# Performance work log

Measured on AMD Instinct MI355X. Metric: run time of the kernel, lower is better.

Reference implementation:

```python
import jax, jax.numpy as jnp
from jax import lax
import numpy as np


D_MODEL = 1024
BATCH = 4
SEQ = 8192
DEPTH = 2
DEC_BATCH = 1
DEC_SEQ = 16384

GRID_W = 64
HEAD_DIM = 64
NA_HEADS = 8
NA_KH_MAX = 8
NA_KW = 16
MLA_HEADS = 8
MLA_Q_RANK = 384
MLA_KV_RANK = 256
MLA_NOPE = 64
MLA_ROPE = 32
MLA_V = 64
MLA_THETA = 10000.0
GQA_Q_HEADS = 16
GQA_KV_HEADS = 4
WINDOW = 128
ROPE_THETA = 500000.0
ROT_DIM = HEAD_DIM // 4
D_FF = 2816
CONV_W = 3
BLOCK_Q = 128
ALPHA = (2 * DEPTH) ** 0.25
BETA = (8 * DEPTH) ** -0.25
NORM_EPS = 1e-5
NA_WIDTH = NA_HEADS * HEAD_DIM
L0_IN = 3 * NA_WIDTH + MLA_Q_RANK + MLA_KV_RANK + MLA_ROPE
L1_IN = (GQA_Q_HEADS + 2 * GQA_KV_HEADS) * HEAD_DIM


def layer_norm(x, g, b):
    xf = x.astype(jnp.float32)
    mu = jnp.mean(xf, axis=-1, keepdims=True)
    xc = xf - mu
    var = jnp.mean(xc * xc, axis=-1, keepdims=True)
    y = xc * lax.rsqrt(var + NORM_EPS)
    return (y * g.astype(jnp.float32) + b.astype(jnp.float32)).astype(x.dtype)


def rms_norm(x, g):
    xf = x.astype(jnp.float32)
    y = xf * lax.rsqrt(jnp.mean(xf * xf, axis=-1, keepdims=True) + NORM_EPS)
    return (y * g.astype(jnp.float32)).astype(x.dtype)


def rope(x, theta, rot_dim):
    S = x.shape[1]
    half = rot_dim // 2
    inv = 1.0 / (theta ** (jnp.arange(0, rot_dim, 2, dtype=jnp.float32) / rot_dim))
    ang = jnp.arange(S, dtype=jnp.float32)[:, None] * inv[None, :]
    cos = jnp.cos(ang)[None, :, None, :]
    sin = jnp.sin(ang)[None, :, None, :]
    xr = x[..., :rot_dim].astype(jnp.float32)
    x1, x2 = xr[..., :half], xr[..., half:]
    rot = jnp.concatenate([x1 * cos - x2 * sin, x2 * cos + x1 * sin], axis=-1)
    return jnp.concatenate([rot.astype(x.dtype), x[..., rot_dim:]], axis=-1)


def neighbourhood_attention(q, k, v, rpb):
    B, S, H, dh = q.shape
    rows = S // GRID_W
    kh = min(NA_KH_MAX, rows)
    n = kh * NA_KW
    col = jnp.arange(GRID_W)
    cs = jnp.clip(col - NA_KW // 2, 0, GRID_W - NA_KW)
    key_cols = cs[:, None] + jnp.arange(NA_KW)[None, :]
    dc = jnp.broadcast_to((key_cols - col[:, None])[:, None, :], (GRID_W, kh, NA_KW))
    scale = dh ** -0.5

    def one_row(args):
        q_r, r = args
        rs = jnp.clip(r - kh // 2, 0, rows - kh)
        key_rows = rs + jnp.arange(kh)
        idx = (key_rows[None, :, None] * GRID_W + key_cols[:, None, :]).reshape(GRID_W, n)
        dr = jnp.broadcast_to((key_rows - r)[None, :, None], (GRID_W, kh, NA_KW))
        bias = rpb[:, dr + NA_KH_MAX - 1, dc + NA_KW - 1].reshape(H, GRID_W, n)
        k_g = k[:, idx]
        v_g = v[:, idx]
        s = jnp.einsum('bqhd,bqnhd->bhqn', q_r, k_g).astype(jnp.float32) * scale
        s = s + bias.astype(jnp.float32)[None]
        p = jax.nn.softmax(s, axis=-1).astype(v.dtype)
        return jnp.einsum('bhqn,bqnhd->bqhd', p, v_g)

    q_rows = q.reshape(B, rows, GRID_W, H, dh).transpose(1, 0, 2, 3, 4)
    out = lax.map(one_row, (q_rows, jnp.arange(rows)))
    return out.transpose(1, 0, 2, 3, 4).reshape(B, S, H * dh)


def mla_attention(q_nope, q_rope, k_nope, k_rope, v):
    B, S, H, _ = q_nope.shape
    nb = S // BLOCK_Q
    scale = (MLA_NOPE + MLA_ROPE) ** -0.5

    def blk(args):
        qn, qr = args
        s = jnp.einsum('bqhd,bkhd->bhqk', qn, k_nope) + jnp.einsum('bqhr,bkr->bhqk', qr, k_rope)
        p = jax.nn.softmax(s.astype(jnp.float32) * scale, axis=-1).astype(v.dtype)
        return jnp.einsum('bhqk,bkhd->bqhd', p, v)

    def to_blocks(t):
        return t.reshape(B, nb, BLOCK_Q, *t.shape[2:]).swapaxes(0, 1)

    out = lax.map(blk, (to_blocks(q_nope), to_blocks(q_rope)))
    return out.swapaxes(0, 1).reshape(B, S, H * MLA_V)


def window_gqa_sink(q, k, v, sinks):
    B, S, Hq, dh = q.shape
    Hkv = k.shape[2]
    G = Hq // Hkv
    nb = S // BLOCK_Q
    pad = ((0, 0), (BLOCK_Q, BLOCK_Q), (0, 0), (0, 0))
    kp = jnp.pad(k, pad).reshape(B, nb + 2, BLOCK_Q, Hkv, dh)
    vp = jnp.pad(v, pad).reshape(B, nb + 2, BLOCK_Q, Hkv, dh)
    kb = jnp.concatenate([kp[:, :-2], kp[:, 1:-1], kp[:, 2:]], axis=2)
    vb = jnp.concatenate([vp[:, :-2], vp[:, 1:-1], vp[:, 2:]], axis=2)
    qb = q.reshape(B, nb, BLOCK_Q, Hkv, G, dh)
    s = jnp.einsum('bnqkgd,bnjkd->bnkgqj', qb, kb).astype(jnp.float32) * (dh ** -0.5)
    blk = jnp.arange(nb)[:, None, None]
    qpos = blk * BLOCK_Q + jnp.arange(BLOCK_Q)[None, :, None]
    kpos = (blk - 1) * BLOCK_Q + jnp.arange(3 * BLOCK_Q)[None, None, :]
    valid = (jnp.abs(qpos - kpos) <= WINDOW) & (kpos >= 0) & (kpos < S)
    s = jnp.where(valid[None, :, None, None], s, -jnp.inf)
    sink = sinks.astype(jnp.float32).reshape(1, 1, Hkv, G, 1, 1)
    m = jnp.maximum(jnp.max(s, axis=-1, keepdims=True), sink)
    p = jnp.exp(s - m)
    p = (p / (jnp.sum(p, axis=-1, keepdims=True) + jnp.exp(sink - m))).astype(v.dtype)
    out = jnp.einsum('bnkgqj,bnjkd->bnqkgd', p, vb)
    return out.reshape(B, S, Hq * dh)


def even_layer(x, w_in, rpb, g_qn, w_q_up, g_kvn, w_kv_up, w_out, ln_g, ln_b):
    B, S, _ = x.shape
    h = x @ w_in
    sizes = [NA_WIDTH, NA_WIDTH, NA_WIDTH, MLA_Q_RANK, MLA_KV_RANK]
    splits = [int(c) for c in np.cumsum(sizes)]
    qa, ka, va, q_lat, kv_lat, k_r = jnp.split(h, splits, axis=-1)
    shp = (B, S, NA_HEADS, HEAD_DIM)
    a_out = neighbourhood_attention(qa.reshape(shp), ka.reshape(shp), va.reshape(shp), rpb)
    qm = (rms_norm(q_lat, g_qn) @ w_q_up).reshape(B, S, MLA_HEADS, MLA_NOPE + MLA_ROPE)
    q_nope = qm[..., :MLA_NOPE]
    q_rope = rope(qm[..., MLA_NOPE:], MLA_THETA, MLA_ROPE)
    kvm = (rms_norm(kv_lat, g_kvn) @ w_kv_up).reshape(B, S, MLA_HEADS, MLA_NOPE + MLA_V)
    k_nope, v_m = kvm[..., :MLA_NOPE], kvm[..., MLA_NOPE:]
    k_rope = rope(k_r[:, :, None, :], MLA_THETA, MLA_ROPE)[:, :, 0]
    b_out = mla_attention(q_nope, q_rope, k_nope, k_rope, v_m)
    mix = jnp.concatenate([a_out, b_out], axis=-1) @ w_out
    return layer_norm(ALPHA * x + mix, ln_g, ln_b)


def odd_layer(x, w_in, sinks, w_out, ln_g, ln_b):
    B, S, _ = x.shape
    h = x @ w_in
    qw = GQA_Q_HEADS * HEAD_DIM
    kw = GQA_KV_HEADS * HEAD_DIM
    q, k, v = jnp.split(h, [qw, qw + kw], axis=-1)
    q = rope(q.reshape(B, S, GQA_Q_HEADS, HEAD_DIM), ROPE_THETA, ROT_DIM)
    k = rope(k.reshape(B, S, GQA_KV_HEADS, HEAD_DIM), ROPE_THETA, ROT_DIM)
    v = v.reshape(B, S, GQA_KV_HEADS, HEAD_DIM)
    mix = window_gqa_sink(q, k, v, sinks) @ w_out
    return layer_norm(ALPHA * x + mix, ln_g, ln_b)


def channel_block(x, w_up, conv_w, conv_b, w_down, ln_g, ln_b):
    S = x.shape[1]
    h = x @ w_up
    hp = jnp.pad(h, ((0, 0), (CONV_W // 2, CONV_W // 2), (0, 0)))
    h = sum(hp[:, j:j + S] * conv_w[j] for j in range(CONV_W)) + conv_b
    gate, val = jnp.split(h, 2, axis=-1)
    y = (jax.nn.gelu(gate, approximate=False) * val) @ w_down
    return layer_norm(ALPHA * x + y, ln_g, ln_b)


def encoder(x, even_params, odd_params, ffn_params):
    for layer in range(DEPTH):
        if layer % 2 == 0:
            x = even_layer(x, *even_params)
        else:
            x = odd_layer(x, *odd_params)
        x = channel_block(x, *ffn_params[layer])
    return x


def setup_inputs(seed: int = 0) -> dict:
    key = jax.random.key(seed)
    ks = iter(jax.random.split(key, 40))

    def nrm(shape, scale):
        return jax.random.normal(next(ks), shape, jnp.float32) * scale

    def gain(n):
        return 1.0 + nrm((n,), 0.01)

    d = D_MODEL
    inp = {}
    inp['x_prompt'] = nrm((BATCH, SEQ, d), 1.0)
    inp['x_sample'] = nrm((DEC_BATCH, DEC_SEQ, d), 1.0)
    inp['l0_w_in'] = nrm((d, L0_IN), d ** -0.5)
    inp['l0_rpb'] = nrm((NA_HEADS, 2 * NA_KH_MAX - 1, 2 * NA_KW - 1), 0.1)
    inp['l0_g_q_norm'] = gain(MLA_Q_RANK)
    inp['l0_w_q_up'] = nrm((MLA_Q_RANK, MLA_HEADS * (MLA_NOPE + MLA_ROPE)), MLA_Q_RANK ** -0.5)
    inp['l0_g_kv_norm'] = gain(MLA_KV_RANK)
    inp['l0_w_kv_up'] = nrm((MLA_KV_RANK, MLA_HEADS * (MLA_NOPE + MLA_V)), MLA_KV_RANK ** -0.5)
    inp['l0_w_out'] = nrm((NA_WIDTH + MLA_HEADS * MLA_V, d), BETA * (NA_WIDTH + MLA_HEADS * MLA_V) ** -0.5)
    inp['l0_ln1_g'] = gain(d)
    inp['l0_ln1_b'] = nrm((d,), 0.01)
    inp['l0_ffn_w_up'] = nrm((d, 2 * D_FF), d ** -0.5)
    inp['l0_ffn_conv_w'] = nrm((CONV_W, 2 * D_FF), CONV_W ** -0.5)
    inp['l0_ffn_conv_b'] = nrm((2 * D_FF,), 0.01)
    inp['l0_ffn_w_down'] = nrm((D_FF, d), BETA * D_FF ** -0.5)
    inp['l0_ln2_g'] = gain(d)
    inp['l0_ln2_b'] = nrm((d,), 0.01)
    inp['l1_w_in'] = nrm((d, L1_IN), d ** -0.5)
    inp['l1_sinks'] = nrm((GQA_Q_HEADS,), 1.0)
    inp['l1_w_out'] = nrm((GQA_Q_HEADS * HEAD_DIM, d), BETA * (GQA_Q_HEADS * HEAD_DIM) ** -0.5)
    inp['l1_ln1_g'] = gain(d)
    inp['l1_ln1_b'] = nrm((d,), 0.01)
    inp['l1_ffn_w_up'] = nrm((d, 2 * D_FF), d ** -0.5)
    inp['l1_ffn_conv_w'] = nrm((CONV_W, 2 * D_FF), CONV_W ** -0.5)
    inp['l1_ffn_conv_b'] = nrm((2 * D_FF,), 0.01)
    inp['l1_ffn_w_down'] = nrm((D_FF, d), BETA * D_FF ** -0.5)
    inp['l1_ln2_g'] = gain(d)
    inp['l1_ln2_b'] = nrm((d,), 0.01)
    return inp


def reference(x_prompt, x_sample,
              l0_w_in, l0_rpb, l0_g_q_norm, l0_w_q_up, l0_g_kv_norm, l0_w_kv_up, l0_w_out,
              l0_ln1_g, l0_ln1_b, l0_ffn_w_up, l0_ffn_conv_w, l0_ffn_conv_b, l0_ffn_w_down,
              l0_ln2_g, l0_ln2_b,
              l1_w_in, l1_sinks, l1_w_out, l1_ln1_g, l1_ln1_b,
              l1_ffn_w_up, l1_ffn_conv_w, l1_ffn_conv_b, l1_ffn_w_down, l1_ln2_g, l1_ln2_b):
    even_params = (l0_w_in, l0_rpb, l0_g_q_norm, l0_w_q_up, l0_g_kv_norm, l0_w_kv_up,
                   l0_w_out, l0_ln1_g, l0_ln1_b)
    odd_params = (l1_w_in, l1_sinks, l1_w_out, l1_ln1_g, l1_ln1_b)
    ffn_params = [
        (l0_ffn_w_up, l0_ffn_conv_w, l0_ffn_conv_b, l0_ffn_w_down, l0_ln2_g, l0_ln2_b),
        (l1_ffn_w_up, l1_ffn_conv_w, l1_ffn_conv_b, l1_ffn_w_down, l1_ln2_g, l1_ln2_b),
    ]
    y_prompt = encoder(x_prompt, even_params, odd_params, ffn_params)
    y_sample = encoder(x_sample, even_params, odd_params, ffn_params)
    return (y_prompt, y_sample)
```

## Files before the change

### kernel.hip

```cpp
#include <hip/hip_runtime.h>
#include <hip/hip_cooperative_groups.h>
#include <cstdio>
namespace cg = cooperative_groups;

#ifndef PROBE_MASK
#define PROBE_MASK 0x0
#endif
#ifndef PROBE_SYNCS
#define PROBE_SYNCS 0
#endif
#ifndef MEGA
#define MEGA 1
#endif

typedef _Float16 hf;
typedef _Float16 h8 __attribute__((ext_vector_type(8)));
typedef _Float16 h4 __attribute__((ext_vector_type(4)));
typedef float f4 __attribute__((ext_vector_type(4)));
typedef float f16v __attribute__((ext_vector_type(16)));
#define MFMA32(a, b, c) __builtin_amdgcn_mfma_f32_32x32x16_f16((a), (b), (c), 0, 0, 0)
#define MFMA16(a, b, c) __builtin_amdgcn_mfma_f32_16x16x32_f16((a), (b), (c), 0, 0, 0)
#define DI __device__ __forceinline__
#define LAS __attribute__((address_space(3)))

constexpr int NT = 512;
constexpr int T = 49152;
constexpr int TP = 32768;
constexpr int DM = 1024;
constexpr int DFF = 2816;
constexpr float LOG2E = 1.4426950408889634f;
constexpr float ALPHA = 1.4142135623730951f;
constexpr float EPS = 1e-5f;
constexpr float NEG_BIG = -1e30f;

constexpr size_t SZ_WIN0 = (size_t)2304 * 1024 * 2, SZ_WQUP = (size_t)768 * 384 * 2, SZ_WKVUP = (size_t)1024 * 256 * 2,
                 SZ_WOUT = (size_t)1024 * 1024 * 2, SZ_WUP = (size_t)5632 * 1024 * 2, SZ_WDN = (size_t)1024 * 2816 * 2,
                 SZ_WIN1 = (size_t)1536 * 1024 * 2;
constexpr size_t OFF_WIN0 = 0, OFF_WQUP = OFF_WIN0 + SZ_WIN0, OFF_WKVUP = OFF_WQUP + SZ_WQUP, OFF_WOUT0 = OFF_WKVUP + SZ_WKVUP,
                 OFF_WUP0 = OFF_WOUT0 + SZ_WOUT, OFF_WDN0 = OFF_WUP0 + SZ_WUP, OFF_WIN1 = OFF_WDN0 + SZ_WDN, OFF_WOUT1 = OFF_WIN1 + SZ_WIN1,
                 OFF_WUP1 = OFF_WOUT1 + SZ_WOUT, OFF_WDN1 = OFF_WUP1 + SZ_WUP, OFF_ROPEM = OFF_WDN1 + SZ_WDN;
constexpr size_t SZ_ROPEM = (size_t)16384 * 16 * 4 * 2, SZ_ROPEG = (size_t)16384 * 8 * 4 * 2;
constexpr size_t OFF_ROPEG = OFF_ROPEM + SZ_ROPEM, OFF_SS = OFF_ROPEG + SZ_ROPEG, SZ_SS = (size_t)T * 8 * 4;
constexpr size_t OFF_R1 = OFF_SS + SZ_SS, SZ_R1 = (size_t)T * 1024 * 2;
constexpr size_t OFF_R2 = OFF_R1 + SZ_R1, SZ_R2 = (size_t)T * 1024 * 2;
constexpr size_t OFF_R3 = OFF_R2 + SZ_R2, SZ_R3 = (size_t)T * 2816 * 2;
constexpr size_t OFF_BAR = OFF_R3 + SZ_R3;
constexpr size_t WS_END = OFF_BAR + 16384;
constexpr size_t OFF_XH = OFF_R1, OFF_QM = OFF_R1;
constexpr size_t OFF_AO = OFF_R2, OFF_QL = OFF_R2, OFF_KVL = OFF_R2 + (size_t)T * 384 * 2;
constexpr size_t OFF_U = OFF_R3;
constexpr size_t OFF_QA = OFF_R3, OFF_KA = OFF_QA + (size_t)T * 512 * 2, OFF_VAT = OFF_KA + (size_t)T * 512 * 2, OFF_KN = OFF_VAT + (size_t)T * 512 * 2,
                 OFF_VMT = OFF_KN + (size_t)T * 512 * 2, OFF_KR = OFF_VMT + (size_t)T * 512 * 2;
constexpr size_t OFF_Q1 = OFF_R3, OFF_K1 = OFF_Q1 + (size_t)T * 1024 * 2, OFF_V1T = OFF_K1 + (size_t)T * 256 * 2;
static_assert(OFF_KR + (size_t)T * 32 * 2 <= WS_END, "L0 attention buffers overflow R3");
static_assert(OFF_V1T + (size_t)T * 256 * 2 <= WS_END, "L1 attention buffers overflow R3");

constexpr int CST = 132;
constexpr int LDS_BYTES = 256 * CST * 4;
constexpr int LDS_TOTAL = LDS_BYTES + 16;

struct Params {
    const float* in[28];
    float* out;
    char* ws;
};

DI void seq_of(int t, int& s0, int& L) { if (t < TP) { s0 = t & ~8191; L = 8192; } else { s0 = TP; L = 16384; } }
DI const float* xrow(const Params& p, int t) { return t < TP ? p.in[0] + (size_t)t * DM : p.in[1] + (size_t)(t - TP) * DM; }
DI h8 cvt8(f4 a, f4 b, float s) { h8 v; v[0] = (hf)(a[0] * s); v[1] = (hf)(a[1] * s); v[2] = (hf)(a[2] * s); v[3] = (hf)(a[3] * s); v[4] = (hf)(b[0] * s); v[5] = (hf)(b[1] * s); v[6] = (hf)(b[2] * s); v[7] = (hf)(b[3] * s); return v; }
DI int tid_opaque() { int t = threadIdx.x; asm volatile("" : "+v"(t)); return t; }
DI float wave_sum(float v) { v += __shfl_xor(v, 32); v += __shfl_xor(v, 16); v += __shfl_xor(v, 8); v += __shfl_xor(v, 4); v += __shfl_xor(v, 2); v += __shfl_xor(v, 1); return v; }

DI void prep_weight(const float* __restrict__ src, const float* __restrict__ g, hf* __restrict__ dst, int K, int Nsrc, int Npad, int mode, char* smem) {
    hf* tl = (hf*)smem;
    const int tid = tid_opaque(), nn = tid & 63, kq = tid >> 6, on = tid >> 3, oc = tid & 7;
    const int ntn = Npad >> 6, ntk = K >> 6;
    for (int tile = blockIdx.x; tile < ntn * ntk; tile += gridDim.x) {
        const int tn = tile % ntn, tk = tile / ntn, n0 = tn * 64, k0 = tk * 64;
        int c0 = n0;
        if (mode == 1) { const int t = n0 >> 7; c0 = (n0 & 64) ? (DFF + t * 64) : (t * 64); }
        const int col = c0 + nn;
        __syncthreads();
#pragma unroll
        for (int r = 0; r < 8; ++r) {
            const int kk = kq + 8 * r;
            float x = 0.f;
            if (col < Nsrc) { x = src[(size_t)(k0 + kk) * Nsrc + col]; if (g) x *= g[k0 + kk]; }
            tl[nn * 72 + kk] = (hf)x;
        }
        __syncthreads();
        *(h8*)(dst + (size_t)(n0 + on) * K + k0 + oc * 8) = *(const h8*)(tl + on * 72 + oc * 8);
    }
}

__device__ void phase_prep(const Params& p, char* smem) {
    const long gtid = (long)blockIdx.x * NT + tid_opaque(), gs = (long)gridDim.x * NT;
    char* ws = p.ws;
    prep_weight(p.in[2], nullptr, (hf*)(ws + OFF_WIN0), 1024, 2208, 2304, 0, smem);
    prep_weight(p.in[5], p.in[4], (hf*)(ws + OFF_WQUP), 384, 768, 768, 0, smem);
    prep_weight(p.in[7], p.in[6], (hf*)(ws + OFF_WKVUP), 256, 1024, 1024, 0, smem);
    prep_weight(p.in[8], nullptr, (hf*)(ws + OFF_WOUT0), 1024, 1024, 1024, 0, smem);
    prep_weight(p.in[11], nullptr, (hf*)(ws + OFF_WUP0), 1024, 5632, 5632, 1, smem);
    prep_weight(p.in[14], nullptr, (hf*)(ws + OFF_WDN0), 2816, 1024, 1024, 0, smem);
    prep_weight(p.in[17], nullptr, (hf*)(ws + OFF_WIN1), 1024, 1536, 1536, 0, smem);
    prep_weight(p.in[19], nullptr, (hf*)(ws + OFF_WOUT1), 1024, 1024, 1024, 0, smem);
    prep_weight(p.in[22], nullptr, (hf*)(ws + OFF_WUP1), 1024, 5632, 5632, 1, smem);
    prep_weight(p.in[25], nullptr, (hf*)(ws + OFF_WDN1), 2816, 1024, 1024, 0, smem);
    hf* xh = (hf*)(ws + OFF_XH);
    for (long idx = gtid; idx < (long)T * 128; idx += gs) {
        const int t = (int)(idx >> 7), c = (int)(idx & 127) * 8;
        const float* xr = xrow(p, t) + c;
        const f4 a = *(const f4*)xr, b = *(const f4*)(xr + 4);
        *(h8*)(xh + (size_t)t * DM + c) = cvt8(a, b, 1.f);
    }
    float* rm = (float*)(ws + OFF_ROPEM); float* rg = (float*)(ws + OFF_ROPEG);
    for (long idx = gtid; idx < 16384L * 24; idx += gs) {
        const int pos = (int)(idx / 24), i = (int)(idx % 24);
        double inv;
        if (i < 16) inv = exp2(-(double)i / 16.0 * 13.287712379549449);
        else inv = exp2(-(double)(i - 16) / 8.0 * 18.931568569324174);
        const float angf = (float)pos * (float)inv;
        const double ang = (double)angf;
        const float c = (float)cos(ang), s = (float)sin(ang);
        if (i < 16) { rm[(size_t)pos * 32 + i] = c; rm[(size_t)pos * 32 + 16 + i] = s; }
        else { rg[(size_t)pos * 16 + (i - 16)] = c; rg[(size_t)pos * 16 + 8 + (i - 16)] = s; }
    }
}

constexpr int HTB = 128 * 64 * 2;
DI int lds_byte(int r, int c) { const int st = (r >> 4) * 2 + (c >> 5), rr = r & 15, cc = c & 31, ob = rr * 64 + cc * 2; return st * 1024 + (ob ^ (((ob >> 9) & 1) << 5)); }
DI void stage_rc(int b, int& R, int& C) { const int st = b / 1024, sb = b % 1024, swz = sb ^ (((sb >> 9) & 1) << 5); R = (st >> 1) * 16 + swz / 64; C = (st & 1) * 32 + (swz % 64) / 2; }

DI void tile_coords(int L, int nM, int nN, int& pm, int& pn) {
    const int nwg = nM * nN;
    int wgid = L; { const int q = nwg / 8, r = nwg % 8, xcd = wgid % 8, off = wgid / 8; wgid = (xcd < r ? xcd * (q + 1) : r * (q + 1) + (xcd - r) * q) + off; }
    const int nig = 8 * nN, gid = wgid / nig, fm = gid * 8, gsz = (nM - fm) < 8 ? (nM - fm) : 8;
    pm = fm + ((wgid % nig) % gsz); pn = (wgid % nig) / gsz;
}

DI void gemm256(const hf* __restrict__ A, int lda, int arow0, const hf* __restrict__ Bt, int K, int bcol, LAS char* lds, f4 (&acc)[2][2][4][2]) {
    const int tid = tid_opaque(), wid = __builtin_amdgcn_readfirstlane(tid >> 6), lane = tid & 63, wr = wid >> 2, wc = wid & 3, fr = lane & 15, fq = lane >> 4;
    const int nt = K >> 6;
    unsigned offA[2], offB[2];
#pragma unroll
    for (int i = 0; i < 2; ++i) {
        int R, C; stage_rc(tid * 16 + i * 8192, R, C);
        offA[i] = (unsigned)(R * lda + C) * 2u;
        offB[i] = (unsigned)(R * K + C) * 2u;
    }
    const char* Ab = (const char*)(A + (long)arow0 * lda);
    const char* Bb = (const char*)(Bt + (long)bcol * K);
    const size_t hA = (size_t)128 * lda * 2, hB = (size_t)128 * K * 2;
    const unsigned ldsw = (unsigned)wid * 1024u;
    const int aoff = lds_byte(wr * 64 + fr, fq * 8), boff = lds_byte(wc * 32 + fr, fq * 8);
#define SA(b, h) (((b) * 2 + (h)) * HTB)
#define SB(b, h) ((4 + (b) * 2 + (h)) * HTB)
#define STAGE_A(b, h, kt) do { _Pragma("unroll") for (int _i = 0; _i < 2; ++_i) \
        __builtin_amdgcn_global_load_lds((const unsigned*)(Ab + (h) * hA + (size_t)(kt) * 128 + offA[_i]), (LAS unsigned*)(lds + SA(b, h) + ldsw + _i * 8192), 16, 0, 0); } while (0)
#define STAGE_B(b, h, kt) do { _Pragma("unroll") for (int _i = 0; _i < 2; ++_i) \
        __builtin_amdgcn_global_load_lds((const unsigned*)(Bb + (h) * hB + (size_t)(kt) * 128 + offB[_i]), (LAS unsigned*)(lds + SB(b, h) + ldsw + _i * 8192), 16, 0, 0); } while (0)
#define LDA(dst, b, h) do { _Pragma("unroll") for (int m = 0; m < 4; ++m) _Pragma("unroll") for (int k = 0; k < 2; ++k) dst[m][k] = *(const LAS h8*)(lds + SA(b, h) + aoff + m * 2048 + k * 1024); } while (0)
#define LDB(dst, b, h) do { _Pragma("unroll") for (int n = 0; n < 2; ++n) _Pragma("unroll") for (int k = 0; k < 2; ++k) dst[n][k] = *(const LAS h8*)(lds + SB(b, h) + boff + n * 2048 + k * 1024); } while (0)
#define MMA(ai, bj, At_, Bt_) do { __builtin_amdgcn_s_setprio(1); _Pragma("unroll") for (int m = 0; m < 4; ++m) _Pragma("unroll") for (int n = 0; n < 2; ++n) _Pragma("unroll") for (int k = 0; k < 2; ++k) \
        acc[ai][bj][m][n] = MFMA16(At_[m][k], Bt_[n][k], acc[ai][bj][m][n]); __builtin_amdgcn_s_setprio(0); } while (0)
#define WAIT_V(n) asm volatile("s_waitcnt vmcnt(" #n ")" ::: "memory")
#define WAIT_L(n) asm volatile("s_waitcnt lgkmcnt(" #n ")" ::: "memory")
#define BAR __builtin_amdgcn_s_barrier()
#define SCHED __builtin_amdgcn_sched_barrier(0)
#pragma unroll
    for (int a_ = 0; a_ < 2; ++a_)
#pragma unroll
        for (int b_ = 0; b_ < 2; ++b_)
#pragma unroll
            for (int m = 0; m < 4; ++m)
#pragma unroll
                for (int n = 0; n < 2; ++n) acc[a_][b_][m][n] = (f4){0.f, 0.f, 0.f, 0.f};
    h8 At[4][2], B0[2][2], B1[2][2];
    WAIT_V(0);
    __syncthreads();
    STAGE_B(0, 0, 0); STAGE_A(0, 0, 0);
    STAGE_B(0, 1, 0); STAGE_A(0, 1, 0);
    if (wr == 1) BAR;
    WAIT_V(4); BAR;
    STAGE_B(1, 0, 1); STAGE_A(1, 0, 1); STAGE_B(1, 1, 1);
    WAIT_V(6); BAR;
    for (int t = 0; t < nt - 2; t += 2) {
        LDB(B0, 0, 0); SCHED; LDA(At, 0, 0); STAGE_A(1, 1, t + 1);
        WAIT_L(8); BAR; WAIT_L(0); MMA(0, 0, At, B0); BAR; SCHED;
        LDB(B1, 0, 1); STAGE_B(0, 0, t + 2);
        BAR; WAIT_L(0); MMA(0, 1, At, B1); BAR;
        LDA(At, 0, 1); STAGE_A(0, 0, t + 2);
        BAR; WAIT_L(0); MMA(1, 0, At, B0); BAR; SCHED;
        STAGE_B(0, 1, t + 2);
        WAIT_V(6); BAR; MMA(1, 1, At, B1); BAR;
        LDB(B0, 1, 0); SCHED; LDA(At, 1, 0); STAGE_A(0, 1, t + 2);
        WAIT_L(8); BAR; WAIT_L(0); MMA(0, 0, At, B0); BAR; SCHED;
        LDB(B1, 1, 1); STAGE_B(1, 0, t + 3);
        BAR; WAIT_L(0); MMA(0, 1, At, B1); BAR;
        LDA(At, 1, 1); STAGE_A(1, 0, t + 3);
        BAR; WAIT_L(0); MMA(1, 0, At, B0); BAR; SCHED;
        STAGE_B(1, 1, t + 3);
        WAIT_V(6); BAR; MMA(1, 1, At, B1); BAR;
    }
    { LDB(B0, 0, 0); LDA(At, 0, 0); STAGE_A(1, 1, nt - 1);
      BAR; WAIT_L(0); MMA(0, 0, At, B0); BAR;
      LDB(B1, 0, 1); BAR; WAIT_L(0); MMA(0, 1, At, B1); BAR;
      LDA(At, 0, 1); WAIT_V(4); BAR; WAIT_L(0); MMA(1, 0, At, B0); MMA(1, 1, At, B1); BAR; }
    { LDB(B0, 1, 0); LDA(At, 1, 0); WAIT_V(2); BAR; WAIT_L(0); MMA(0, 0, At, B0); BAR;
      LDB(B1, 1, 1); WAIT_V(0); BAR; WAIT_L(0); MMA(0, 1, At, B1); BAR;
      LDA(At, 1, 1); BAR; WAIT_L(0); MMA(1, 0, At, B0); MMA(1, 1, At, B1); BAR; }
    if (wr == 0) BAR;
#undef SA
#undef SB
// ... 573 lines not shown
#pragma unroll
    for (int e = 0; e < 16; ++e) { oA0[e] = 0.f; oA1[e] = 0.f; oB0[e] = 0.f; oB1[e] = 0.f; }
    const hf *kq0, *kq1, *vq0, *vq1; int kst0, kst1;
    {
        int row = tid / 13, kc = tid % 13; if (kc == 12) kc = 0;
        if (kc < 8) { kq0 = a.K + (size_t)row * a.ks + kc * 8; kst0 = a.ks; } else { kq0 = a.Kx + (size_t)row * 32 + (kc - 8) * 8; kst0 = 32; }
        const int p1 = tid + NT < 832 ? tid + NT : tid;
        row = p1 / 13; kc = p1 % 13; if (kc == 12) kc = 0;
        if (kc < 8) { kq1 = a.K + (size_t)row * a.ks + kc * 8; kst1 = a.ks; } else { kq1 = a.Kx + (size_t)row * 32 + (kc - 8) * 8; kst1 = 32; }
        int d = tid / 9, c = tid % 9; if (c == 8) c = 0;
        vq0 = a.Vt + (size_t)d * T + c * 8;
        const int p2 = tid + NT < 576 ? tid + NT : tid;
        d = p2 / 9; c = p2 % 9; if (c == 8) c = 0;
        vq1 = a.Vt + (size_t)d * T + c * 8;
    }
    const unsigned k1dst = wid < 5 ? (unsigned)(8192 + wid * 1024) : 0xffffffffu, v1dst = wid < 1 ? (unsigned)(KSLOT + 8192 + wid * 1024) : 0xffffffffu;
    auto issue = [&](int kt) {
        const int ktc = kt < a.nkt ? kt : a.nkt - 1;
        const size_t tok0 = (size_t)(a.kt0 + 64 * ktc);
        const unsigned sb = (unsigned)((kt % NST) * SLOT), dump = (unsigned)(DUMP + wid * 1024);
        __builtin_amdgcn_global_load_lds((const unsigned*)(kq0 + tok0 * kst0), (LAS unsigned*)(lds + sb + wid * 1024), 16, 0, 0);
        __builtin_amdgcn_global_load_lds((const unsigned*)(kq1 + tok0 * kst1), (LAS unsigned*)(lds + (k1dst != 0xffffffffu ? sb + k1dst : dump)), 16, 0, 0);
        __builtin_amdgcn_global_load_lds((const unsigned*)(vq0 + tok0), (LAS unsigned*)(lds + sb + KSLOT + wid * 1024), 16, 0, 0);
        __builtin_amdgcn_global_load_lds((const unsigned*)(vq1 + tok0), (LAS unsigned*)(lds + (v1dst != 0xffffffffu ? sb + v1dst : dump)), 16, 0, 0);
    };
#pragma unroll
    for (int s = 0; s < 6; ++s) asm volatile("" :: "v"(qA[s]), "v"(qB[s]));
    asm volatile("s_waitcnt vmcnt(0)" ::: "memory");
    __syncthreads();
    issue(0); issue(1); issue(2); issue(3);
    asm volatile("s_waitcnt vmcnt(12)" ::: "memory");
    __builtin_amdgcn_s_barrier();
    asm volatile("" ::: "memory");
    const int koff = ql * KROWB + 16 * h, voff = KSLOT + ql * VROWB + 8 * h;
    int cb = 0;
    for (int kt = 0; kt < a.nkt; ++kt) {
        issue(kt + 4);
        const LAS char* kb = lds + cb * SLOT + koff;
        const LAS char* vb = lds + cb * SLOT + voff;
        f16v xA0, xA1, xB0, xB1;
#pragma unroll
        for (int e = 0; e < 16; ++e) { xA0[e] = 0.f; xA1[e] = 0.f; xB0[e] = 0.f; xB1[e] = 0.f; }
        h8 k0 = *(const LAS h8*)kb, k1 = *(const LAS h8*)(kb + 32 * KROWB);
#pragma unroll
        for (int s = 0; s < 6; ++s) {
            h8 n0 = k0, n1 = k1;
            if (s < 5) { n0 = *(const LAS h8*)(kb + 32 * (s + 1)); n1 = *(const LAS h8*)(kb + 32 * KROWB + 32 * (s + 1)); }
            xA0 = MFMA32(k0, qA[s], xA0); xB0 = MFMA32(k0, qB[s], xB0);
            xA1 = MFMA32(k1, qA[s], xA1); xB1 = MFMA32(k1, qB[s], xB1);
            k0 = n0; k1 = n1;
        }
        float alA, alB;
        {
            float mx = xA0[0];
#pragma unroll
            for (int e = 1; e < 16; ++e) mx = fmaxf(mx, xA0[e]);
#pragma unroll
            for (int e = 0; e < 16; ++e) mx = fmaxf(mx, xA1[e]);
            mx = fmaxf(mx, __shfl_xor(mx, 32));
            const float mn = fmaxf(mA, mx); alA = __builtin_amdgcn_exp2f(mA - mn); mA = mn;
            float ps = 0.f;
#pragma unroll
            for (int e = 0; e < 16; ++e) { const float p0 = __builtin_amdgcn_exp2f(xA0[e] - mn); xA0[e] = p0; const float p1 = __builtin_amdgcn_exp2f(xA1[e] - mn); xA1[e] = p1; ps += p0 + p1; }
            lA = lA * alA + ps;
#pragma unroll
            for (int e = 0; e < 16; ++e) { oA0[e] *= alA; oA1[e] *= alA; }
        }
        {
            float mx = xB0[0];
#pragma unroll
            for (int e = 1; e < 16; ++e) mx = fmaxf(mx, xB0[e]);
#pragma unroll
            for (int e = 0; e < 16; ++e) mx = fmaxf(mx, xB1[e]);
            mx = fmaxf(mx, __shfl_xor(mx, 32));
            const float mn = fmaxf(mB, mx); alB = __builtin_amdgcn_exp2f(mB - mn); mB = mn;
            float ps = 0.f;
#pragma unroll
            for (int e = 0; e < 16; ++e) { const float p0 = __builtin_amdgcn_exp2f(xB0[e] - mn); xB0[e] = p0; const float p1 = __builtin_amdgcn_exp2f(xB1[e] - mn); xB1[e] = p1; ps += p0 + p1; }
            lB = lB * alB + ps;
#pragma unroll
            for (int e = 0; e < 16; ++e) { oB0[e] *= alB; oB1[e] *= alB; }
        }
#pragma unroll
        for (int i = 0; i < 2; ++i)
#pragma unroll
            for (int sp = 0; sp < 2; ++sp) {
                h8 pA, pB;
#pragma unroll
                for (int j = 0; j < 8; ++j) { pA[j] = (hf)(i == 0 ? xA0[8 * sp + j] : xA1[8 * sp + j]); pB[j] = (hf)(i == 0 ? xB0[8 * sp + j] : xB1[8 * sp + j]); }
#pragma unroll
                for (int dt = 0; dt < 2; ++dt) {
                    const LAS char* vp = vb + dt * 32 * VROWB + 64 * i + 32 * sp;
                    const h4 v0 = *(const LAS h4*)vp, v1 = *(const LAS h4*)(vp + 16);
                    h8 vf; vf[0] = v0[0]; vf[1] = v0[1]; vf[2] = v0[2]; vf[3] = v0[3]; vf[4] = v1[0]; vf[5] = v1[1]; vf[6] = v1[2]; vf[7] = v1[3];
                    if (dt == 0) { oA0 = MFMA32(vf, pA, oA0); oB0 = MFMA32(vf, pB, oB0); } else { oA1 = MFMA32(vf, pA, oA1); oB1 = MFMA32(vf, pB, oB1); }
                }
            }
        asm volatile("s_waitcnt vmcnt(12)" ::: "memory");
        __builtin_amdgcn_s_barrier();
        asm volatile("" ::: "memory");
        cb = cb == NST - 1 ? 0 : cb + 1;
    }
    asm volatile("s_waitcnt vmcnt(0)" ::: "memory");
    lA += __shfl_xor(lA, 32); lB += __shfl_xor(lB, 32);
    const float ia = 1.f / lA, ib = 1.f / lB;
    hf* opA = a.O + (size_t)(a.t0 + rowA) * 1024; hf* opB = opA + (size_t)32 * 1024;
#pragma unroll
    for (int g = 0; g < 4; ++g) {
        h4 v;
        v[0] = (hf)(oA0[4 * g] * ia); v[1] = (hf)(oA0[4 * g + 1] * ia); v[2] = (hf)(oA0[4 * g + 2] * ia); v[3] = (hf)(oA0[4 * g + 3] * ia); *(h4*)(opA + 8 * g + 4 * h) = v;
        v[0] = (hf)(oA1[4 * g] * ia); v[1] = (hf)(oA1[4 * g + 1] * ia); v[2] = (hf)(oA1[4 * g + 2] * ia); v[3] = (hf)(oA1[4 * g + 3] * ia); *(h4*)(opA + 32 + 8 * g + 4 * h) = v;
        v[0] = (hf)(oB0[4 * g] * ib); v[1] = (hf)(oB0[4 * g + 1] * ib); v[2] = (hf)(oB0[4 * g + 2] * ib); v[3] = (hf)(oB0[4 * g + 3] * ib); *(h4*)(opB + 8 * g + 4 * h) = v;
        v[0] = (hf)(oB1[4 * g] * ib); v[1] = (hf)(oB1[4 * g + 1] * ib); v[2] = (hf)(oB1[4 * g + 2] * ib); v[3] = (hf)(oB1[4 * g + 3] * ib); *(h4*)(opB + 32 + 8 * g + 4 * h) = v;
    }
}

__device__ void phase_attn0(const Params& p, char* smem) {
    char* ws = p.ws;
    const int tid = tid_opaque();
    for (int it = blockIdx.x; it < 768 + 1536; it += gridDim.x) {
        AttnArgs a{};
        a.O = (hf*)(ws + OFF_AO);
        if (it < 768) {
            int head, s0, L, t0;
            if (it < 512) { const int u = (it & 7) + 8 * (it >> 7), qb = (it >> 3) & 15; const int sq = u >> 3; head = u & 7; s0 = sq * 8192; L = 8192; t0 = s0 + qb * 512; }
            else { const int j = it - 512; head = j & 7; s0 = TP; L = 16384; t0 = s0 + (j >> 3) * 512; }
            a.Q = (const hf*)p.out + head * 96; a.qs = 768;
            a.K = (const hf*)(ws + OFF_KN) + head * 64; a.ks = 512;
            a.Kx = (const hf*)(ws + OFF_KR);
            a.Vt = (const hf*)(ws + OFF_VMT) + (size_t)head * 64 * T;
            a.O += 512 + head * 64;
            a.t0 = t0; a.kt0 = s0; a.nkt = L / 64;
            mla_item64(a, smem);
        } else {
            const int i2 = it - 768, head = i2 & 7, qblk = i2 >> 3, t0 = qblk * 256;
            int s0, L; seq_of(t0, s0, L);
            const int rows = L / 64, R0 = (t0 - s0) / 64;
            int rs0 = R0 - 4; rs0 = rs0 < 0 ? 0 : (rs0 > rows - 8 ? rows - 8 : rs0);
            int rs1 = R0 + 3 - 4; rs1 = rs1 < 0 ? 0 : (rs1 > rows - 8 ? rows - 8 : rs1);
            __syncthreads();
            float* biasL = (float*)(smem + 24576);
            for (int i = tid; i < 465; i += NT) biasL[i] = p.in[3][head * 465 + i] * LOG2E;
            a.Q = (const hf*)(ws + OFF_QA) + head * 64; a.qs = 512;
            a.K = (const hf*)(ws + OFF_KA) + head * 64; a.ks = 512;
            a.Vt = (const hf*)(ws + OFF_VAT) + (size_t)head * 64 * T;
            a.O += head * 64;
            a.t0 = t0; a.kt0 = s0 + 64 * rs0; a.nkt = rs1 + 8 - rs0;
            a.R0 = R0; a.rows = rows; a.kr0 = rs0;
            attn_item<64, AT_NA>(a, smem);
        }
    }
}

DI void swa_item2(const AttnArgs& a, const hf* QB, hf* OB, float sinkB, char* smem) {
    constexpr int KST = 72, VST = 68;
    hf* Ks = (hf*)smem;
    hf* Vs = Ks + 64 * KST;
    const int tid = tid_opaque(), lane = tid & 63, wave = tid >> 6, ql = lane & 31, h = lane >> 5;
    const int qrow = 32 * wave + ql;
    h8 qa[4], qb[4];
    {
        const hf* pa = a.Q + (size_t)(a.t0 + qrow) * a.qs + 8 * h; const hf* pb = QB + (size_t)(a.t0 + qrow) * a.qs + 8 * h;
#pragma unroll
        for (int s = 0; s < 4; ++s) { qa[s] = *(const h8*)(pa + 16 * s); qb[s] = *(const h8*)(pb + 16 * s); }
    }
    float mA = a.sink, mB = sinkB, lA = (h == 0) ? 1.f : 0.f, lB = lA;
    f16v oA0, oA1, oB0, oB1;
#pragma unroll
    for (int e = 0; e < 16; ++e) { oA0[e] = 0.f; oA1[e] = 0.f; oB0[e] = 0.f; oB1[e] = 0.f; }
    const int pq = a.qpos0 + qrow, pqw = a.qpos0 + 32 * wave;
    const int krow = tid >> 3, kkc = tid & 7;
    const hf* kbase = a.K + (size_t)(a.kt0 + krow) * a.ks + kkc * 8;
    const hf* vbase = a.Vt + (size_t)krow * T + a.kt0 + kkc * 8;
    h8 rk = *(const h8*)kbase, rv = *(const h8*)vbase;
    for (int kt = 0; kt < a.nkt; ++kt) {
        __syncthreads();
        *(h8*)(Ks + krow * KST + kkc * 8) = rk;
        {
            h4 lo, hi; lo[0] = rv[0]; lo[1] = rv[1]; lo[2] = rv[2]; lo[3] = rv[3]; hi[0] = rv[4]; hi[1] = rv[5]; hi[2] = rv[6]; hi[3] = rv[7];
            *(h4*)(Vs + krow * VST + kkc * 8) = lo; *(h4*)(Vs + krow * VST + kkc * 8 + 4) = hi;
        }
        __syncthreads();
        if (kt + 1 < a.nkt) { rk = *(const h8*)(kbase + (size_t)(64 * (kt + 1)) * a.ks); rv = *(const h8*)(vbase + 64 * (kt + 1)); }
        const int pk0 = a.kpos0 + 64 * kt;
        if ((pk0 <= pqw + 31 + 128) && (pk0 + 63 >= pqw - 128)) {
            f16v xA0, xA1, xB0, xB1;
#pragma unroll
            for (int e = 0; e < 16; ++e) { xA0[e] = 0.f; xA1[e] = 0.f; xB0[e] = 0.f; xB1[e] = 0.f; }
            const hf* kp = Ks + ql * KST + 8 * h;
#pragma unroll
            for (int s = 0; s < 4; ++s) {
                const h8 k0 = *(const h8*)(kp + 16 * s), k1 = *(const h8*)(kp + 32 * KST + 16 * s);
                xA0 = MFMA32(k0, qa[s], xA0); xB0 = MFMA32(k0, qb[s], xB0);
                xA1 = MFMA32(k1, qa[s], xA1); xB1 = MFMA32(k1, qb[s], xB1);
            }
            if (!((pk0 >= pqw + 31 - 128) && (pk0 + 63 <= pqw + 128))) {
                const int base = pk0 + 4 * h - pq + 128;
#pragma unroll
                for (int e = 0; e < 16; ++e) {
                    const unsigned t0 = (unsigned)(base + (e & 3) + 8 * (e >> 2)), t1 = t0 + 32u;
                    if (t0 > 256u) { xA0[e] = NEG_BIG; xB0[e] = NEG_BIG; }
                    if (t1 > 256u) { xA1[e] = NEG_BIG; xB1[e] = NEG_BIG; }
                }
            }
            float mxa = xA0[0], mxb = xB0[0];
#pragma unroll
            for (int e = 1; e < 16; ++e) { mxa = fmaxf(mxa, xA0[e]); mxb = fmaxf(mxb, xB0[e]); }
#pragma unroll
            for (int e = 0; e < 16; ++e) { mxa = fmaxf(mxa, xA1[e]); mxb = fmaxf(mxb, xB1[e]); }
            const float pa_ = __shfl_xor(mxa, 32), pb_ = __shfl_xor(mxb, 32);
            const float mna = fmaxf(mA, fmaxf(mxa, pa_)), mnb = fmaxf(mB, fmaxf(mxb, pb_));
            const float alA = __builtin_amdgcn_exp2f(mA - mna), alB = __builtin_amdgcn_exp2f(mB - mnb); mA = mna; mB = mnb;
            float psa = 0.f, psb = 0.f;
#pragma unroll
            for (int e = 0; e < 16; ++e) {
                const float p0 = __builtin_amdgcn_exp2f(xA0[e] - mna), q0 = __builtin_amdgcn_exp2f(xB0[e] - mnb), p1 = __builtin_amdgcn_exp2f(xA1[e] - mna), q1 = __builtin_amdgcn_exp2f(xB1[e] - mnb);
                xA0[e] = p0; xB0[e] = q0; xA1[e] = p1; xB1[e] = q1; psa += p0 + p1; psb += q0 + q1;
            }
            lA = lA * alA + psa; lB = lB * alB + psb;
#pragma unroll
            for (int e = 0; e < 16; ++e) { oA0[e] *= alA; oB0[e] *= alB; oA1[e] *= alA; oB1[e] *= alB; }
#pragma unroll
            for (int i = 0; i < 2; ++i)
#pragma unroll
                for (int sp = 0; sp < 2; ++sp) {
                    h8 pA, pB;
#pragma unroll
                    for (int j = 0; j < 8; ++j) { pA[j] = (hf)(i == 0 ? xA0[8 * sp + j] : xA1[8 * sp + j]); pB[j] = (hf)(i == 0 ? xB0[8 * sp + j] : xB1[8 * sp + j]); }
#pragma unroll
                    for (int dt = 0; dt < 2; ++dt) {
                        const hf* vp = Vs + (32 * dt + ql) * VST + 32 * i + 16 * sp + 4 * h;
                        const h4 v0 = *(const h4*)vp, v1 = *(const h4*)(vp + 8);
                        h8 vf; vf[0] = v0[0]; vf[1] = v0[1]; vf[2] = v0[2]; vf[3] = v0[3]; vf[4] = v1[0]; vf[5] = v1[1]; vf[6] = v1[2]; vf[7] = v1[3];
                        if (dt == 0) { oA0 = MFMA32(vf, pA, oA0); oB0 = MFMA32(vf, pB, oB0); } else { oA1 = MFMA32(vf, pA, oA1); oB1 = MFMA32(vf, pB, oB1); }
                    }
                }
        }
    }
    lA += __shfl_xor(lA, 32); lB += __shfl_xor(lB, 32);
    const float ia = 1.f / lA, ib = 1.f / lB;
    hf* opA = a.O + (size_t)(a.t0 + qrow) * 1024; hf* opB = OB + (size_t)(a.t0 + qrow) * 1024;
#pragma unroll
    for (int g = 0; g < 4; ++g) {
        h4 v;
        v[0] = (hf)(oA0[4 * g] * ia); v[1] = (hf)(oA0[4 * g + 1] * ia); v[2] = (hf)(oA0[4 * g + 2] * ia); v[3] = (hf)(oA0[4 * g + 3] * ia); *(h4*)(opA + 8 * g + 4 * h) = v;
        v[0] = (hf)(oA1[4 * g] * ia); v[1] = (hf)(oA1[4 * g + 1] * ia); v[2] = (hf)(oA1[4 * g + 2] * ia); v[3] = (hf)(oA1[4 * g + 3] * ia); *(h4*)(opA + 32 + 8 * g + 4 * h) = v;
        v[0] = (hf)(oB0[4 * g] * ib); v[1] = (hf)(oB0[4 * g + 1] * ib); v[2] = (hf)(oB0[4 * g + 2] * ib); v[3] = (hf)(oB0[4 * g + 3] * ib); *(h4*)(opB + 8 * g + 4 * h) = v;
        v[0] = (hf)(oB1[4 * g] * ib); v[1] = (hf)(oB1[4 * g + 1] * ib); v[2] = (hf)(oB1[4 * g + 2] * ib); v[3] = (hf)(oB1[4 * g + 3] * ib); *(h4*)(opB + 32 + 8 * g + 4 * h) = v;
    }
}

__device__ void phase_attn1(const Params& p, char* smem) {
    char* ws = p.ws;
    for (int it = blockIdx.x; it < 192 * 8; it += gridDim.x) {
        const int pr = it & 7, hq = 2 * pr, qblk = it >> 3, t0 = qblk * 256, hkv = hq >> 2;
        int s0, L; seq_of(t0, s0, L);
        const int qpos0 = t0 - s0;
        const int ks = qpos0 - 128 < 0 ? 0 : qpos0 - 128, ke = qpos0 + 384 > L ? L : qpos0 + 384;
        AttnArgs a{};
        a.Q = (const hf*)(ws + OFF_Q1) + hq * 64; a.qs = 1024;
        a.K = (const hf*)(ws + OFF_K1) + hkv * 64; a.ks = 256;
        a.Vt = (const hf*)(ws + OFF_V1T) + (size_t)hkv * 64 * T;
        a.O = (hf*)(ws + OFF_AO) + hq * 64;
        a.t0 = t0; a.kt0 = s0 + ks; a.nkt = (ke - ks) / 64;
        a.qpos0 = qpos0; a.kpos0 = ks; a.sink = p.in[18][hq] * LOG2E;
        swa_item2(a, a.Q + 64, a.O + 64, p.in[18][hq + 1] * LOG2E, smem);
    }
}

__device__ void phase_ln(const Params& p, const float* g, const float* b, bool last) {
    const int lane = tid_opaque() & 63;
    const int gw = (blockIdx.x * NT + tid_opaque()) >> 6, nw = gridDim.x * (NT / 64);
    hf* Xh = (hf*)(p.ws + OFF_XH);
    f4 gg[4], bb[4];
#pragma unroll
    for (int i = 0; i < 2; ++i) { gg[2 * i] = *(const f4*)(g + i * 512 + lane * 8); gg[2 * i + 1] = *(const f4*)(g + i * 512 + lane * 8 + 4); bb[2 * i] = *(const f4*)(b + i * 512 + lane * 8); bb[2 * i + 1] = *(const f4*)(b + i * 512 + lane * 8 + 4); }
    for (int row = gw; row < T; row += nw) {
        hf* y = Xh + (size_t)row * DM;
        f4 v[4];
#pragma unroll
        for (int i = 0; i < 2; ++i) {
            const h8 hv = *(const h8*)(y + i * 512 + lane * 8);
            v[2 * i] = (f4){(float)hv[0], (float)hv[1], (float)hv[2], (float)hv[3]}; v[2 * i + 1] = (f4){(float)hv[4], (float)hv[5], (float)hv[6], (float)hv[7]};
        }
        float s = 0.f;
#pragma unroll
        for (int i = 0; i < 4; ++i) s += v[i][0] + v[i][1] + v[i][2] + v[i][3];
        const float mu = wave_sum(s) * (1.f / 1024.f);
        float q = 0.f;
#pragma unroll
        for (int i = 0; i < 4; ++i) { v[i] = v[i] - mu; q += v[i][0] * v[i][0] + v[i][1] * v[i][1] + v[i][2] * v[i][2] + v[i][3] * v[i][3]; }
        const float rstd = rsqrtf(wave_sum(q) * (1.f / 1024.f) + EPS);
#pragma unroll
        for (int i = 0; i < 2; ++i) {
            const f4 o0 = v[2 * i] * rstd * gg[2 * i] + bb[2 * i], o1 = v[2 * i + 1] * rstd * gg[2 * i + 1] + bb[2 * i + 1];
            if (last) { float* op = p.out + (size_t)row * DM + i * 512 + lane * 8; *(f4*)op = o0; *(f4*)(op + 4) = o1; }
            else *(h8*)(y + i * 512 + lane * 8) = cvt8(o0, o1, 1.f);
        }
    }
}


#define XB_TMO      128
#define XB_XCNT(j)  (256  + 64 * (j))
#define XB_XSUB(j)  (1280 + 64 * (j))
#define XB_XGEN(j)  (2304 + 64 * (j))
#define XB_TOP      3328
#define XB_TOPGEN   3392
#define XCD_BAR_WORDS 3456
#define XB_SPIN_CAP (1u << 18)
DI unsigned xb_ld(unsigned* p)              { return __hip_atomic_load(p, __ATOMIC_RELAXED, __HIP_MEMORY_SCOPE_AGENT); }
DI unsigned xb_add(unsigned* p, unsigned v) { return __hip_atomic_fetch_add(p, v, __ATOMIC_RELAXED, __HIP_MEMORY_SCOPE_AGENT); }
DI unsigned xb_xcc_id() { return (unsigned)__builtin_amdgcn_s_getreg((3 << 11) | 20) & 0xFu; }
#define XB_SPIN(cond, bar) do { unsigned _sp = 0; while (cond) { __builtin_amdgcn_s_sleep(1); \
    if ((++_sp & 255u) == 0u) { if (xb_ld(&(bar)[XB_TMO])) break; if (_sp > XB_SPIN_CAP) { atomicAdd(&(bar)[XB_TMO], 1u); break; } } } } while (0)
struct XcdBarrier { unsigned* bar; unsigned x; volatile LAS unsigned* st; };
DI XcdBarrier xcd_barrier_post(unsigned* bar, volatile LAS unsigned* st) {
    XcdBarrier b; b.bar = bar; b.x = xb_xcc_id(); b.st = st;
    if (threadIdx.x == 0) (void)xb_add(&bar[XB_XCNT(b.x)], 1u);
    return b;
}
DI void xcd_barrier_complete(unsigned* bar, unsigned x, unsigned& nloc, unsigned& nx) {
    const unsigned G = gridDim.x * gridDim.y * gridDim.z;
    unsigned sum, cnt, mine, sp = 0u;
    for (;;) {
        sum = 0u; cnt = 0u; mine = 0u;
#pragma unroll
        for (unsigned j = 0; j < 16; ++j) { const unsigned c = xb_ld(&bar[XB_XCNT(j)]); sum += c; cnt += (c > 0u) ? 1u : 0u; mine = (j == x) ? c : mine; }
        if (sum == G) break;
        __builtin_amdgcn_s_sleep(1);
        if ((++sp & 255u) == 0u) { if (xb_ld(&bar[XB_TMO])) break; if (sp > XB_SPIN_CAP) { atomicAdd(&bar[XB_TMO], 1u); break; } }
    }
    nloc = mine > 0u ? mine : 1u; nx = cnt > 0u ? cnt : 1u;
}
DI void xcd_barrier(const XcdBarrier& b) {
    asm volatile("s_waitcnt vmcnt(0)" ::: "memory");
    __syncthreads();
    if (threadIdx.x == 0) {
        unsigned* bar = b.bar;
        __builtin_amdgcn_s_waitcnt(0);
        unsigned nloc = b.st[0], nx = b.st[1];
        if (nloc == 0u) { xcd_barrier_complete(bar, b.x, nloc, nx); b.st[0] = nloc; b.st[1] = nx; }
        const unsigned old = xb_add(&bar[XB_XSUB(b.x)], 1u);
        const unsigned gen = old / nloc;
        if (old + 1u == (gen + 1u) * nloc) {
            __builtin_amdgcn_fence(__ATOMIC_RELEASE, "agent");
            asm volatile("s_waitcnt vmcnt(0)" ::: "memory");
            const unsigned og = xb_add(&bar[XB_TOP], 1u);
            const unsigned tg = og / nx;
            if (og + 1u == (tg + 1u) * nx) xb_add(&bar[XB_TOPGEN], 1u);
            else XB_SPIN(xb_ld(&bar[XB_TOPGEN]) == tg, bar);
            __builtin_amdgcn_fence(__ATOMIC_ACQUIRE, "agent");
            xb_add(&bar[XB_XGEN(b.x)], 1u);
            asm volatile("s_waitcnt vmcnt(0)" ::: "memory");
        } else {
            XB_SPIN(xb_ld(&bar[XB_XGEN(b.x)]) == gen, bar);
            __builtin_amdgcn_fence(__ATOMIC_ACQUIRE, "agent");
            asm volatile("s_waitcnt vmcnt(0)" ::: "memory");
        }
    }
    __syncthreads();
}

constexpr int NPHASE = 16;
template <int PH> DI void run_phase(const Params& p, char* smem) {
    char* ws = p.ws;
    if (PH == 0) phase_prep(p, smem);
    else if (PH == 1) phase_gemm<G_IN0>(p, smem, (const hf*)(ws + OFF_XH), 1024, (const hf*)(ws + OFF_WIN0), 9, nullptr, nullptr);
    else if (PH == 2) phase_gemm<G_UP>(p, smem, (const hf*)(ws + OFF_QL), 384, (const hf*)(ws + OFF_WQUP), 3, nullptr, nullptr);
    else if (PH == 3) phase_attn0(p, smem);
    else if (PH == 4) phase_gemm<G_RES>(p, smem, (const hf*)(ws + OFF_AO), 1024, (const hf*)(ws + OFF_WOUT0), 4, nullptr, nullptr);
    else if (PH == 5) phase_ln(p, p.in[9], p.in[10], false);
    else if (PH == 6) phase_gemm<G_FFN>(p, smem, (const hf*)(ws + OFF_XH), 1024, (const hf*)(ws + OFF_WUP0), 22, p.in[12], p.in[13]);
    else if (PH == 7) phase_gemm<G_RES>(p, smem, (const hf*)(ws + OFF_U), 2816, (const hf*)(ws + OFF_WDN0), 4, nullptr, nullptr);
    else if (PH == 8) phase_ln(p, p.in[15], p.in[16], false);
    else if (PH == 9) phase_gemm<G_IN1>(p, smem, (const hf*)(ws + OFF_XH), 1024, (const hf*)(ws + OFF_WIN1), 6, nullptr, nullptr);
    else if (PH == 10) phase_attn1(p, smem);
    else if (PH == 11) phase_gemm<G_RES>(p, smem, (const hf*)(ws + OFF_AO), 1024, (const hf*)(ws + OFF_WOUT1), 4, nullptr, nullptr);
    else if (PH == 12) phase_ln(p, p.in[20], p.in[21], false);
    else if (PH == 13) phase_gemm<G_FFN>(p, smem, (const hf*)(ws + OFF_XH), 1024, (const hf*)(ws + OFF_WUP1), 22, p.in[23], p.in[24]);
    else if (PH == 14) phase_gemm<G_RES>(p, smem, (const hf*)(ws + OFF_U), 2816, (const hf*)(ws + OFF_WDN1), 4, nullptr, nullptr);
    else if (PH == 15) phase_ln(p, p.in[26], p.in[27], true);
}

template <int LO, int HI> struct PhaseLoop {
    static DI void run(const Params& p, char* smem, const XcdBarrier& xb) {
        for (int r = 0; r < ((PROBE_MASK >> LO) & 1) + 1; ++r) run_phase<LO>(p, smem);
        if (LO + 1 < HI) {
            if (LO == 0) cg::this_grid().sync(); else xcd_barrier(xb);
            for (int r = 0; r < PROBE_SYNCS; ++r) xcd_barrier(xb);
            PhaseLoop<LO + 1, HI>::run(p, smem, xb);
        }
    }
};
template <int HI> struct PhaseLoop<HI, HI> { static DI void run(const Params&, char*, const XcdBarrier&) {} };

__global__ void __launch_bounds__(NT) mega_kernel(Params p) {
    extern __shared__ __attribute__((aligned(16))) char smem[];
    volatile LAS unsigned* st = (volatile LAS unsigned*)(LAS char*)(smem + LDS_BYTES);
    if (threadIdx.x == 0) { st[0] = 0u; st[1] = 0u; }
    __syncthreads();
    const XcdBarrier xb = xcd_barrier_post((unsigned*)(p.ws + OFF_BAR), st);
    PhaseLoop<0, NPHASE>::run(p, smem, xb);
}
extern "C" void kernel_launch(void* const* d_in, const int* in_sizes, int n_in, void* d_out, int out_size, void* d_ws, size_t ws_size, hipStream_t stream) {
    static int grid = 0;
    if (grid == 0) {
        if (n_in != 28 || out_size != T * DM || ws_size < WS_END) { fprintf(stderr, "kernel_launch: unexpected shapes (n_in %d out %d ws %zu need %zu)\n", n_in, out_size, ws_size, (size_t)WS_END); grid = -1; return; }
        int dev = 0, cus = 0, per_cu = 0;
        (void)hipGetDevice(&dev);
        (void)hipDeviceGetAttribute(&cus, hipDeviceAttributeMultiprocessorCount, dev);
        if (hipFuncSetAttribute((const void*)mega_kernel, hipFuncAttributeMaxDynamicSharedMemorySize, LDS_TOTAL) != hipSuccess) fprintf(stderr, "kernel_launch: hipFuncSetAttribute failed\n");
        if (hipOccupancyMaxActiveBlocksPerMultiprocessor(&per_cu, (const void*)mega_kernel, NT, LDS_TOTAL) != hipSuccess || per_cu < 1) { fprintf(stderr, "kernel_launch: occupancy query failed (%d)\n", per_cu); per_cu = 1; }
        grid = cus;
    }
    if (grid < 0) return;
    Params p{};
    for (int i = 0; i < 28; ++i) p.in[i] = (const float*)d_in[i];
    p.out = (float*)d_out; p.ws = (char*)d_ws;
#if MEGA
    if (hipMemsetAsync((char*)d_ws + OFF_BAR, 0, XCD_BAR_WORDS * 4, stream) != hipSuccess) { fprintf(stderr, "kernel_launch: hipMemsetAsync of the barrier words failed\n"); return; }
    void* args[] = {&p};
    hipError_t e = hipLaunchCooperativeKernel((const void*)mega_kernel, dim3(grid), dim3(NT), args, LDS_TOTAL, stream);
    if (e != hipSuccess) fprintf(stderr, "cooperative launch failed: %s (grid %d)\n", hipGetErrorString(e), grid);
#endif
}
```

Baseline: 5.081 ms.

## Stage full KV window in LDS once per KV head for layer-1 attention

```diff
diff --git a/kernel.hip b/kernel.hip
--- a/kernel.hip
+++ b/kernel.hip
@@ -57,8 +57,11 @@
 
 constexpr int CST = 132;
 constexpr int LDS_BYTES = 256 * CST * 4;
-constexpr int LDS_TOTAL = LDS_BYTES + 16;
-
+constexpr int SWA_TILE = 64 * 72 * 2 + 64 * 68 * 2;
+constexpr int LDS_ST = 8 * SWA_TILE;
+constexpr int LDS_TOTAL = LDS_ST + 16;
+
+static_assert(LDS_ST >= LDS_BYTES, "barrier words must sit behind every phase's LDS image");
 struct Params {
     const float* in[28];
     float* out;
@@ -938,10 +941,26 @@
     }
 }
 
-DI void swa_item2(const AttnArgs& a, const hf* QB, hf* OB, float sinkB, char* smem) {
+DI void swa_stage(const AttnArgs& a, char* smem) {
     constexpr int KST = 72, VST = 68;
-    hf* Ks = (hf*)smem;
-    hf* Vs = Ks + 64 * KST;
+    const int tid = tid_opaque(), krow = tid >> 3, kkc = tid & 7;
+    const hf* kbase = a.K + (size_t)(a.kt0 + krow) * a.ks + kkc * 8;
+    const hf* vbase = a.Vt + (size_t)krow * T + a.kt0 + kkc * 8;
+    h8 rk[8], rv[8];
+#pragma unroll
+    for (int kt = 0; kt < 8; ++kt) if (kt < a.nkt) { rk[kt] = *(const h8*)(kbase + (size_t)(64 * kt) * a.ks); rv[kt] = *(const h8*)(vbase + 64 * kt); }
+    __syncthreads();
+#pragma unroll
+    for (int kt = 0; kt < 8; ++kt) if (kt < a.nkt) {
+        hf* Ks = (hf*)(smem + kt * SWA_TILE); hf* Vs = Ks + 64 * KST;
+        *(h8*)(Ks + krow * KST + kkc * 8) = rk[kt];
+        h4 lo, hi; lo[0] = rv[kt][0]; lo[1] = rv[kt][1]; lo[2] = rv[kt][2]; lo[3] = rv[kt][3]; hi[0] = rv[kt][4]; hi[1] = rv[kt][5]; hi[2] = rv[kt][6]; hi[3] = rv[kt][7];
+        *(h4*)(Vs + krow * VST + kkc * 8) = lo; *(h4*)(Vs + krow * VST + kkc * 8 + 4) = hi;
+    }
+    __syncthreads();
+}
+DI void swa_pair(const AttnArgs& a, const hf* QB, hf* OB, float sinkB, char* smem) {
+    constexpr int KST = 72, VST = 68;
     const int tid = tid_opaque(), lane = tid & 63, wave = tid >> 6, ql = lane & 31, h = lane >> 5;
     const int qrow = 32 * wave + ql;
     h8 qa[4], qb[4];
@@ -955,19 +974,9 @@
 #pragma unroll
     for (int e = 0; e < 16; ++e) { oA0[e] = 0.f; oA1[e] = 0.f; oB0[e] = 0.f; oB1[e] = 0.f; }
     const int pq = a.qpos0 + qrow, pqw = a.qpos0 + 32 * wave;
-    const int krow = tid >> 3, kkc = tid & 7;
-    const hf* kbase = a.K + (size_t)(a.kt0 + krow) * a.ks + kkc * 8;
-    const hf* vbase = a.Vt + (size_t)krow * T + a.kt0 + kkc * 8;
-    h8 rk = *(const h8*)kbase, rv = *(const h8*)vbase;
     for (int kt = 0; kt < a.nkt; ++kt) {
-        __syncthreads();
-        *(h8*)(Ks + krow * KST + kkc * 8) = rk;
-        {
-            h4 lo, hi; lo[0] = rv[0]; lo[1] = rv[1]; lo[2] = rv[2]; lo[3] = rv[3]; hi[0] = rv[4]; hi[1] = rv[5]; hi[2] = rv[6]; hi[3] = rv[7];
-            *(h4*)(Vs + krow * VST + kkc * 8) = lo; *(h4*)(Vs + krow * VST + kkc * 8 + 4) = hi;
-        }
-        __syncthreads();
-        if (kt + 1 < a.nkt) { rk = *(const h8*)(kbase + (size_t)(64 * (kt + 1)) * a.ks); rv = *(const h8*)(vbase + 64 * (kt + 1)); }
+        const hf* Ks = (const hf*)(smem + kt * SWA_TILE);
+        const hf* Vs = Ks + 64 * KST;
         const int pk0 = a.kpos0 + 64 * kt;
         if ((pk0 <= pqw + 31 + 128) && (pk0 + 63 >= pqw - 128)) {
             f16v xA0, xA1, xB0, xB1;
@@ -1038,19 +1047,24 @@
 
 __device__ void phase_attn1(const Params& p, char* smem) {
     char* ws = p.ws;
-    for (int it = blockIdx.x; it < 192 * 8; it += gridDim.x) {
-        const int pr = it & 7, hq = 2 * pr, qblk = it >> 3, t0 = qblk * 256, hkv = hq >> 2;
+    for (int it = blockIdx.x; it < 192 * 4; it += gridDim.x) {
+        const int hkv = it & 3, qblk = it >> 2, t0 = qblk * 256;
         int s0, L; seq_of(t0, s0, L);
         const int qpos0 = t0 - s0;
         const int ks = qpos0 - 128 < 0 ? 0 : qpos0 - 128, ke = qpos0 + 384 > L ? L : qpos0 + 384;
         AttnArgs a{};
-        a.Q = (const hf*)(ws + OFF_Q1) + hq * 64; a.qs = 1024;
+        a.qs = 1024;
         a.K = (const hf*)(ws + OFF_K1) + hkv * 64; a.ks = 256;
         a.Vt = (const hf*)(ws + OFF_V1T) + (size_t)hkv * 64 * T;
-        a.O = (hf*)(ws + OFF_AO) + hq * 64;
         a.t0 = t0; a.kt0 = s0 + ks; a.nkt = (ke - ks) / 64;
-        a.qpos0 = qpos0; a.kpos0 = ks; a.sink = p.in[18][hq] * LOG2E;
-        swa_item2(a, a.Q + 64, a.O + 64, p.in[18][hq + 1] * LOG2E, smem);
+        a.qpos0 = qpos0; a.kpos0 = ks;
+        swa_stage(a, smem);
+#pragma unroll 1
+        for (int pr = 0; pr < 2; ++pr) {
+            const int hq = 4 * hkv + 2 * pr;
+            a.Q = (const hf*)(ws + OFF_Q1) + hq * 64; a.O = (hf*)(ws + OFF_AO) + hq * 64; a.sink = p.in[18][hq] * LOG2E;
+            swa_pair(a, a.Q + 64, a.O + 64, p.in[18][hq + 1] * LOG2E, smem);
+        }
     }
 }
 
@@ -1183,7 +1197,7 @@
 
 __global__ void __launch_bounds__(NT) mega_kernel(Params p) {
     extern __shared__ __attribute__((aligned(16))) char smem[];
-    volatile LAS unsigned* st = (volatile LAS unsigned*)(LAS char*)(smem + LDS_BYTES);
+    volatile LAS unsigned* st = (volatile LAS unsigned*)(LAS char*)(smem + LDS_ST);
     if (threadIdx.x == 0) { st[0] = 0u; st[1] = 0u; }
     __syncthreads();
     const XcdBarrier xb = xcd_barrier_post((unsigned*)(p.ws + OFF_BAR), st);
```

New measurement: 5.044 ms. No clear change (-0.7%).
